# Kernel optimization log

Hardware: AMD Instinct MI355X
Metric: run time of the kernel (lower is better)

Reference implementation:

```python
import math
import jax
import jax.numpy as jnp
from jax import lax

D_MODEL = 2048
BATCH = 2
SEQ = 8192
DEPTH = 2
DEC_BATCH = 16
DEC_SEQ = 64
PAST_LEN = 4096

CHUNK = 64
Q_BLOCK = 128
N_MIXERS = 2
N_LAYERS_A = (DEPTH + N_MIXERS - 1) // N_MIXERS
N_LAYERS_B = DEPTH // N_MIXERS
HEAD_DIM = 128
N_HEADS_A = D_MODEL // HEAD_DIM
N_KV_A = 4
GROUP_A = N_HEADS_A // N_KV_A
N_IDX_HEADS = 16
IDX_DIM = 128
TOPK_MAX = 256
REL_BUCKETS = 32
REL_MAX_DIST = 128
N_HEADS_B = D_MODEL // HEAD_DIM
D_FF = 4 * D_MODEL
PLE_DIM = 256
LN_EPS = 1e-5
DEEPNORM_ALPHA = (2 * DEPTH) ** 0.25
DEEPNORM_BETA = (8 * DEPTH) ** -0.25
NEG_INF = -1e30
WIDTHS_A = (N_HEADS_A * HEAD_DIM, N_KV_A * HEAD_DIM, N_KV_A * HEAD_DIM,
            N_IDX_HEADS * IDX_DIM, IDX_DIM, N_IDX_HEADS)
SPLIT_A = [sum(WIDTHS_A[:i + 1]) for i in range(len(WIDTHS_A) - 1)]
D_IN_A = sum(WIDTHS_A)
D_IN_B = 3 * N_HEADS_B * HEAD_DIM


def layer_norm(x, g, b):
    xf = x.astype(jnp.float32)
    mu = jnp.mean(xf, axis=-1, keepdims=True)
    var = jnp.mean(jnp.square(xf - mu), axis=-1, keepdims=True)
    y = (xf - mu) * lax.rsqrt(var + LN_EPS)
    return (y * g.astype(jnp.float32) + b.astype(jnp.float32)).astype(x.dtype)


def t5_bucket(rel):
    nb = REL_BUCKETS // 2
    n = -rel
    ret = jnp.where(n < 0, nb, 0)
    n = jnp.abs(n)
    max_exact = nb // 2
    nf = jnp.maximum(n, 1).astype(jnp.float32)
    large = max_exact + (jnp.log(nf / max_exact) / math.log(REL_MAX_DIST / max_exact)
                         * (nb - max_exact)).astype(jnp.int32)
    large = jnp.minimum(large, nb - 1)
    return ret + jnp.where(n < max_exact, n, large)


def dsa_project(x, w_in):
    B, T, _ = x.shape
    q, k, v, qi, ki, wi = jnp.split(x @ w_in, SPLIT_A, axis=-1)
    q = q.reshape(B, T, N_KV_A, GROUP_A, HEAD_DIM)
    k = k.reshape(B, T, N_KV_A, HEAD_DIM)
    v = v.reshape(B, T, N_KV_A, HEAD_DIM)
    qi = qi.reshape(B, T, N_IDX_HEADS, IDX_DIM)
    return q, k, v, qi, ki, wi


def dsa_attend(q, qi, wi, q_pos, k_all, v_all, ki_all, topk, rel_bias):
    B, Tq = q.shape[0], q.shape[1]
    S = k_all.shape[1]
    rel = jax.nn.relu(jnp.einsum('bthd,bsd->bths', qi, ki_all).astype(jnp.float32) * IDX_DIM ** -0.5)
    w = wi.astype(jnp.float32) * N_IDX_HEADS ** -0.5
    score = jnp.einsum('bth,bths->bts', w, rel)
    k_pos = jnp.arange(S, dtype=jnp.int32)
    admissible = (k_pos[None, :] // CHUNK) <= (q_pos[:, None] // CHUNK)
    score = jnp.where(admissible[None], score, NEG_INF)
    _, idx = lax.top_k(score, topk)
    valid = (idx // CHUNK) <= (q_pos[None, :, None] // CHUNK)
    bidx = jnp.arange(B)[:, None, None]
    k_sel = k_all[bidx, idx]
    v_sel = v_all[bidx, idx]
    logits = jnp.einsum('btkgd,btskd->btkgs', q, k_sel).astype(jnp.float32) * HEAD_DIM ** -0.5
    bias = rel_bias[t5_bucket(idx - q_pos[None, :, None])].astype(jnp.float32)
    bias = bias.reshape(B, Tq, topk, N_KV_A, GROUP_A).transpose(0, 1, 3, 4, 2)
    logits = jnp.where(valid[:, :, None, None, :], logits + bias, NEG_INF)
    p = jax.nn.softmax(logits, axis=-1).astype(v_all.dtype)
    o = jnp.einsum('btkgs,btskd->btkgd', p, v_sel)
    return o.reshape(B, Tq, N_HEADS_A * HEAD_DIM)


def to_blocks(a):
    B, T = a.shape[0], a.shape[1]
    return a.reshape((B, T // Q_BLOCK, Q_BLOCK) + a.shape[2:]).swapaxes(0, 1)


def from_blocks(o):
    nblk, B = o.shape[0], o.shape[1]
    return o.swapaxes(0, 1).reshape((B, nblk * Q_BLOCK) + o.shape[3:])


def mixer_a_prompt(x, w_in, w_out, rel_bias):
    B, T, _ = x.shape
    q, k, v, qi, ki, wi = dsa_project(x, w_in)
    topk = min(TOPK_MAX, T // 4)
    starts = jnp.arange(T // Q_BLOCK, dtype=jnp.int32) * Q_BLOCK

    def one_block(args):
        qb, qib, wib, start = args
        q_pos = start + jnp.arange(Q_BLOCK, dtype=jnp.int32)
        return dsa_attend(qb, qib, wib, q_pos, k, v, ki, topk, rel_bias)

    o = from_blocks(lax.map(one_block, (to_blocks(q), to_blocks(qi), to_blocks(wi), starts)))
    return o @ w_out, k, v, ki


def mixer_a_sample(x, cache_k, cache_v, cache_ki, w_in, w_out, rel_bias):
    B, n, _ = x.shape
    P = cache_k.shape[1]
    q, k, v, qi, ki, wi = dsa_project(x, w_in)
    k_all = jnp.concatenate([cache_k, k], axis=1)
    v_all = jnp.concatenate([cache_v, v], axis=1)
    ki_all = jnp.concatenate([cache_ki, ki], axis=1)
    topk = min(TOPK_MAX, (P + n) // 4)
    q_pos = P + jnp.arange(n, dtype=jnp.int32)
    o = dsa_attend(q, qi, wi, q_pos, k_all, v_all, ki_all, topk, rel_bias)
    return o @ w_out, k, v, ki


def sb_project(x, w_in):
    B, T, _ = x.shape
    q, k, v = jnp.split(x @ w_in, 3, axis=-1)
    shp = (B, T, N_HEADS_B, HEAD_DIM)
    return q.reshape(shp), k.reshape(shp), v.reshape(shp)


def sb_attend(q, k_all, v_all, q_pos):
    B, Tq = q.shape[0], q.shape[1]
    S = k_all.shape[1]
    z = jnp.einsum('bthd,bshd->bhts', q, k_all).astype(jnp.float32) * HEAD_DIM ** -0.5
    k_pos = jnp.arange(S, dtype=jnp.int32)
    m = k_pos[None, :] < q_pos[:, None]
    log_1m = jnp.where(m, jax.nn.log_sigmoid(-z), 0.0)
    later = lax.cumsum(log_1m, axis=3, reverse=True) - log_1m
    a = jnp.where(m, jnp.exp(jax.nn.log_sigmoid(z) + later), 0.0).astype(v_all.dtype)
    o = jnp.einsum('bhts,bshd->bthd', a, v_all)
    return o.reshape(B, Tq, N_HEADS_B * HEAD_DIM)


def mixer_b_prompt(x, w_in, w_out):
    B, T, _ = x.shape
    q, k, v = sb_project(x, w_in)
    starts = jnp.arange(T // Q_BLOCK, dtype=jnp.int32) * Q_BLOCK

    def one_block(args):
        qb, start = args
        q_pos = start + jnp.arange(Q_BLOCK, dtype=jnp.int32)
        return sb_attend(qb, k, v, q_pos)

    o = from_blocks(lax.map(one_block, (to_blocks(q), starts)))
    return o @ w_out, k, v


def mixer_b_sample(x, cache_k, cache_v, w_in, w_out):
    B, n, _ = x.shape
    P = cache_k.shape[1]
    q, k, v = sb_project(x, w_in)
    k_all = jnp.concatenate([cache_k, k], axis=1)
    v_all = jnp.concatenate([cache_v, v], axis=1)
    q_pos = P + jnp.arange(n, dtype=jnp.int32)
    o = sb_attend(q, k_all, v_all, q_pos)
    return o @ w_out, k, v


def finish_layer(x, mix, p_i, ln1g, ln1b, ln2g, ln2b, wu, wd, wp, wg):
    x = layer_norm(DEEPNORM_ALPHA * x + mix, ln1g, ln1b)
    h = jnp.square(jax.nn.relu(x @ wu)) @ wd
    x = layer_norm(DEEPNORM_ALPHA * x + h, ln2g, ln2b)
    return x + jax.nn.sigmoid(x @ wg) * (p_i @ wp)


def setup_inputs(seed: int = 0) -> dict:
    key = jax.random.key(seed)
    ks = jax.random.split(key, 22)

    def nrm(k, shape, scale=1.0):
        return jax.random.normal(k, shape, jnp.float32) * scale

    hd_a = N_HEADS_A * HEAD_DIM
    hd_b = N_HEADS_B * HEAD_DIM
    return {
        'x_prompt': nrm(ks[0], (BATCH, SEQ, D_MODEL)),
        'x_sample': nrm(ks[1], (DEC_BATCH, DEC_SEQ, D_MODEL)),
        'cache_k_a': nrm(ks[2], (N_LAYERS_A, DEC_BATCH, PAST_LEN, N_KV_A, HEAD_DIM)),
        'cache_v_a': nrm(ks[3], (N_LAYERS_A, DEC_BATCH, PAST_LEN, N_KV_A, HEAD_DIM)),
        'cache_kidx_a': nrm(ks[4], (N_LAYERS_A, DEC_BATCH, PAST_LEN, IDX_DIM)),
        'cache_k_b': nrm(ks[5], (N_LAYERS_B, DEC_BATCH, PAST_LEN, N_HEADS_B, HEAD_DIM)),
        'cache_v_b': nrm(ks[6], (N_LAYERS_B, DEC_BATCH, PAST_LEN, N_HEADS_B, HEAD_DIM)),
        'p_prompt': nrm(ks[7], (DEPTH, BATCH, SEQ, PLE_DIM)),
        'p_sample': nrm(ks[8], (DEPTH, DEC_BATCH, DEC_SEQ, PLE_DIM)),
        'rel_bias': nrm(ks[9], (REL_BUCKETS, N_HEADS_A), 0.5),
        'w_in_a': nrm(ks[10], (N_LAYERS_A, D_MODEL, D_IN_A), D_MODEL ** -0.5),
        'w_out_a': nrm(ks[11], (N_LAYERS_A, hd_a, D_MODEL), DEEPNORM_BETA * hd_a ** -0.5),
        'w_in_b': nrm(ks[12], (N_LAYERS_B, D_MODEL, D_IN_B), D_MODEL ** -0.5),
        'w_out_b': nrm(ks[13], (N_LAYERS_B, hd_b, D_MODEL), DEEPNORM_BETA * hd_b ** -0.5),
        'ln1_g': 1.0 + nrm(ks[14], (DEPTH, D_MODEL), 0.01),
        'ln1_b': nrm(ks[15], (DEPTH, D_MODEL), 0.01),
        'ln2_g': 1.0 + nrm(ks[16], (DEPTH, D_MODEL), 0.01),
        'ln2_b': nrm(ks[17], (DEPTH, D_MODEL), 0.01),
        'w_up': nrm(ks[18], (DEPTH, D_MODEL, D_FF), D_MODEL ** -0.5),
        'w_down': nrm(ks[19], (DEPTH, D_FF, D_MODEL), DEEPNORM_BETA * D_FF ** -0.5),
        'w_ple': nrm(ks[20], (DEPTH, PLE_DIM, D_MODEL), PLE_DIM ** -0.5),
        'w_ple_gate': nrm(ks[21], (DEPTH, D_MODEL, D_MODEL), D_MODEL ** -0.5),
    }


def reference(x_prompt, x_sample, cache_k_a, cache_v_a, cache_kidx_a, cache_k_b, cache_v_b,
              p_prompt, p_sample, rel_bias, w_in_a, w_out_a, w_in_b, w_out_b,
              ln1_g, ln1_b, ln2_g, ln2_b, w_up, w_down, w_ple, w_ple_gate):
    xp, xs = x_prompt, x_sample
    ka_p, va_p, kia_p, kb_p, vb_p = [], [], [], [], []
    ka_s, va_s, kia_s, kb_s, vb_s = [], [], [], [], []
    for i in range(DEPTH):
        j = i // N_MIXERS
        if i % N_MIXERS == 0:
            mix_p, k_new, v_new, ki_new = mixer_a_prompt(xp, w_in_a[j], w_out_a[j], rel_bias)
            ka_p.append(k_new)
            va_p.append(v_new)
            kia_p.append(ki_new)
            mix_s, k_new, v_new, ki_new = mixer_a_sample(xs, cache_k_a[j], cache_v_a[j], cache_kidx_a[j],
                                                         w_in_a[j], w_out_a[j], rel_bias)
            ka_s.append(k_new)
            va_s.append(v_new)
            kia_s.append(ki_new)
        else:
            mix_p, k_new, v_new = mixer_b_prompt(xp, w_in_b[j], w_out_b[j])
            kb_p.append(k_new)
            vb_p.append(v_new)
            mix_s, k_new, v_new = mixer_b_sample(xs, cache_k_b[j], cache_v_b[j], w_in_b[j], w_out_b[j])
            kb_s.append(k_new)
            vb_s.append(v_new)
        xp = finish_layer(xp, mix_p, p_prompt[i], ln1_g[i], ln1_b[i], ln2_g[i], ln2_b[i],
                          w_up[i], w_down[i], w_ple[i], w_ple_gate[i])
        xs = finish_layer(xs, mix_s, p_sample[i], ln1_g[i], ln1_b[i], ln2_g[i], ln2_b[i],
                          w_up[i], w_down[i], w_ple[i], w_ple_gate[i])
    return (xp, xs,
            jnp.stack(ka_p), jnp.stack(va_p), jnp.stack(kia_p), jnp.stack(kb_p), jnp.stack(vb_p),
            jnp.stack(ka_s), jnp.stack(va_s), jnp.stack(kia_s), jnp.stack(kb_s), jnp.stack(vb_s))
```

## Files before the change

kernel.hip:

```cpp
#include <hip/hip_runtime.h>
#include <cstdio>
#include <cstdint>
#ifndef MK_PER_PHASE
#define MK_PER_PHASE 0
#endif
#ifndef MK_PH_MASK
#define MK_PH_MASK 0xffffffffu
#endif
constexpr int NWAVES = 8, NTHREADS = 512;
constexpr int DM = 2048, SEQ = 8192, MP = 16384, DECB = 16, DECS = 64, MS = 1024, MT = 17408, PAST = 4096, SALL = 4160;
constexpr int NINA = 5264, NINA_PAD = 5376, NINB = 6144, DFF = 8192, PLE = 256, HD = 128, KVW = 512, TOPK = 256;
constexpr float LN_EPS = 1e-5f, ALPHA = 1.41421356237309515f;
constexpr float QK_SCALE = 0.08838834764831845f;
constexpr float WI_SCALE = 0.25f * 0.08838834764831845f;
constexpr int NPH = 19;

constexpr size_t O_Y = 0;
constexpr size_t O_KAP = (size_t)MT * DM, O_VAP = O_KAP + (size_t)MP * KVW, O_KIP = O_VAP + (size_t)MP * KVW;
constexpr size_t O_KBP = O_KIP + (size_t)MP * HD, O_VBP = O_KBP + (size_t)MP * DM;
constexpr size_t O_KAS = O_VBP + (size_t)MP * DM, O_VAS = O_KAS + (size_t)MS * KVW, O_KIS = O_VAS + (size_t)MS * KVW;
constexpr size_t O_KBS = O_KIS + (size_t)MS * HD, O_VBS = O_KBS + (size_t)MS * DM, O_END = O_VBS + (size_t)MS * DM;
static_assert(O_END == 127008768, "d_out layout");

constexpr size_t MiB = 1u << 20;
constexpr size_t WS_CTL = 0, CTL_ZERO_BYTES = 1 * MiB;
constexpr size_t WS_WINA = 2 * MiB, WS_WOUTA = 23 * MiB, WS_WINB = 31 * MiB, WS_WOUTB = 55 * MiB, WS_WUP = 63 * MiB, WS_WDOWN = 127 * MiB, WS_WG = 191 * MiB, WS_WP = 207 * MiB;
constexpr size_t WS_PB = 210 * MiB, WS_XB = 228 * MiB, WS_X1B = 296 * MiB, WS_X2B = 364 * MiB, WS_QB = 432 * MiB, WS_OB = 500 * MiB, WS_QIB = 568 * MiB;
constexpr size_t WS_KAP = 636 * MiB, WS_VAP = 652 * MiB, WS_KAS = 668 * MiB, WS_VAS = 733 * MiB, WS_KIP = 798 * MiB, WS_KIS = 802 * MiB, WS_WI = 819 * MiB;
constexpr size_t WS_IDX = 821 * MiB, WS_CNT = 838 * MiB, WS_RES = 840 * MiB, WS_Y0 = 976 * MiB, WS_PW = 1112 * MiB, WS_H = 1248 * MiB;
constexpr size_t WS_SCP = 1248 * MiB  , WS_SCS = 1760 * MiB, WS_END = 1777 * MiB;
static_assert(WS_WINA + (size_t)NINA_PAD * DM * 2 <= WS_WOUTA && WS_PB + (size_t)2 * MT * PLE * 2 <= WS_XB && WS_XB + (size_t)MT * DM * 2 <= WS_X1B && WS_KAS + (size_t)DECB * SALL * KVW * 2 <= WS_VAS
              && WS_KIS + (size_t)DECB * SALL * HD * 2 <= WS_WI && WS_WI + (size_t)MT * 16 * 4 <= WS_IDX && WS_IDX + (size_t)MT * TOPK * 4 <= WS_CNT && WS_RES + (size_t)MT * DM * 4 <= WS_Y0
              && WS_H + (size_t)MT * DFF * 2 <= WS_SCS && WS_SCP + (size_t)MP * SEQ * 4 <= WS_SCS && WS_SCS + (size_t)MS * SALL * 4 <= WS_END, "d_ws map");
constexpr size_t D_VAP = (WS_VAP - WS_KAP) / 2, D_KAS = (WS_KAS - WS_KAP) / 2, D_VAS = (WS_VAS - WS_KAP) / 2, D_KIS = (WS_KIS - WS_KIP) / 2;
constexpr int CW_BAR = 4096;
constexpr int CW_QSC = 8192;

constexpr int RING_BYTES = 135168;
constexpr int LDSCTL_OFF = RING_BYTES, MISC_OFF = LDSCTL_OFF + 320;
constexpr int LDS_BYTES = 147456;
static_assert(MISC_OFF + 128 <= LDS_BYTES, "LDS map");

#define GAS __attribute__((address_space(1)))
#define LAS __attribute__((address_space(3)))
typedef unsigned short bf16;
typedef unsigned v4u __attribute__((ext_vector_type(4)));
typedef unsigned v2u __attribute__((ext_vector_type(2)));
typedef float f32x4 __attribute__((ext_vector_type(4)));
// ... 7 lines not shown
__device__ __forceinline__ float bf_lo(unsigned w) { return __uint_as_float(w << 16); }
__device__ __forceinline__ float bf_hi(unsigned w) { return __uint_as_float(w & 0xffff0000u); }
__device__ __forceinline__ float dot2bf(unsigned a, unsigned b, float c) { return __builtin_amdgcn_fdot2_f32_bf16(__builtin_bit_cast(bf16x2_t, a), __builtin_bit_cast(bf16x2_t, b), c, false); }
namespace pg8 {
#define PG8_LAS __attribute__((address_space(3)))
typedef unsigned short bf16_t;
typedef short bf16x8 __attribute__((ext_vector_type(8)));
typedef float f32x4 __attribute__((ext_vector_type(4)));
typedef unsigned u32x4 __attribute__((ext_vector_type(4)));
constexpr int BM = 256, BK = 64, HALF = 128, HTB = HALF * BK * 2  , STAGE_BYTES = 8 * HTB, NXCD = 8, WGM = 8;

__host__ __device__ __forceinline__ int lds_byte(int r, int c) { const int st = (r >> 4) * 2 + (c >> 5), rr = r & 15, cc = c & 31, ob = rr * 64 + cc * 2; return st * 1024 + (ob ^ (((ob >> 9) & 1) << 5)); }
__host__ __device__ __forceinline__ void stage_rc(int b, int& R, int& C) { const int st = b / 1024, sb = b % 1024, swz = sb ^ (((sb >> 9) & 1) << 5); R = (st >> 1) * 16 + swz / 64; C = (st & 1) * 32 + (swz % 64) / 2; }
__host__ __device__ __forceinline__ int perm32(int rho) { const int n = rho >> 4, i = rho & 15; return 8 * (i >> 2) + 4 * n + (i & 3); }

struct Unit { int pm, pn; };
struct Gemm { const bf16_t* A; const bf16_t* Bt; int M, N, K; };

struct StaticOrder {
    int nM, nN, nwg, G, c;
    __host__ __device__ void init(int M, int N, int G_, int c_) { nM = M / BM; nN = N / BM; nwg = nM * nN; G = G_; c = c_; }
    __host__ __device__ bool next(int i, Unit& u) const {
        const long L = (long)i * G + c; if (L >= nwg) return false;
        int wgid = (int)L; { const int q = nwg / NXCD, r = nwg % NXCD, xcd = wgid % NXCD, off = wgid / NXCD; wgid = (xcd < r ? xcd * (q + 1) : r * (q + 1) + (xcd - r) * q) + off; }
        const int nig = WGM * nN, gid = wgid / nig, fm = gid * WGM, gsz = (nM - fm) < WGM ? (nM - fm) : WGM;
        u.pm = fm + ((wgid % nig) % gsz); u.pn = (wgid % nig) / gsz; return true;
    }
    __device__ __forceinline__ void a_ready(const Unit&) const {}
    __device__ __forceinline__ void done(const Unit&) const {}
};

__device__ __forceinline__ unsigned cvt_pk_bf16(float lo, float hi) { unsigned r; asm volatile("v_cvt_pk_bf16_f32 %0, %1, %2" : "=v"(r) : "v"(lo), "v"(hi)); return r; }
typedef float f32x2 __attribute__((ext_vector_type(2)));
__device__ __forceinline__ void st_bf16x8(bf16_t* p, const f32x4& a, const f32x4& b) { u32x4 w; w.x = ::pk2(a[0], a[1]); w.y = ::pk2(a[2], a[3]); w.z = ::pk2(b[0], b[1]); w.w = ::pk2(b[2], b[3]); *(u32x4*)p = w; }
__device__ __forceinline__ void st_f32x8(float* p, const f32x4& a, const f32x4& b) { *(f32x4*)p = a; *(f32x4*)(p + 4) = b; }
#define PG8_EPI_LOOP(...) \
    _Pragma("unroll") for (int ai = 0; ai < 2; ++ai) _Pragma("unroll") for (int m = 0; m < 4; ++m) { const int row = u.pm * BM + ai * HALF + wr * 64 + m * 16 + fr; \
        _Pragma("unroll") for (int bj = 0; bj < 2; ++bj) { const int cl = bj * HALF + wc * 32 + 8 * fq; const f32x4 v0 = acc[ai][bj][m][0], v1 = acc[ai][bj][m][1]; __VA_ARGS__ } }
#define PG8_EPI_LOOP_F(...) \
    _Pragma("unroll") for (int ai = 0; ai < 2; ++ai) _Pragma("unroll") for (int m = 0; m < 4; ++m) { const int row = u.pm * BM + ai * HALF + wr * 64 + m * 16 + fr; \
        _Pragma("unroll") for (int bj = 0; bj < 2; ++bj) { const int cl = bj * HALF + wc * 32 + 8 * fq; const f32x4 v0 = acc[ai][bj][m][0], v1 = acc[ai][bj][m][1]; __VA_ARGS__ } asm volatile("" ::: "memory"); }
// ... 19 lines not shown
};
struct EpiInB {
    static constexpr bool PERM = true, AFTER_DRAIN = false;
    bf16_t* Q; float* out;
    __device__ __forceinline__ void operator()(const f32x4 (&acc)[2][2][4][2], const Unit& u, int wr, int wc, int fr, int fq) const {
        const int pn = u.pn; const bool samp = u.pm >= 64;
        PG8_EPI_LOOP(
            if (pn < 8) st_bf16x8(Q + (size_t)row * ::DM + pn * BM + cl, v0, v1);
            else { const bool isv = pn >= 16; const int c = (pn - (isv ? 16 : 8)) * BM + cl;
                float* of = out + (samp ? (isv ? ::O_VBS : ::O_KBS) + (size_t)(row - ::MP) * ::DM : (isv ? ::O_VBP : ::O_KBP) + (size_t)row * ::DM) + c; st_f32x8(of, v0, v1); }
        )
    }
};
struct EpiResid {
    static constexpr bool PERM = true, AFTER_DRAIN = false;
    const float* xa; const float* xb; float* RES;
    __device__ __forceinline__ void operator()(const f32x4 (&acc)[2][2][4][2], const Unit& u, int wr, int wc, int fr, int fq) const {
        const float* xin = (u.pm >= 64) ? xb : xa; const int pn = u.pn;
        PG8_EPI_LOOP_F(
            const size_t off = (size_t)row * ::DM + pn * BM + cl; const f32x4 x0 = *(const f32x4*)(xin + off), x1 = *(const f32x4*)(xin + off + 4);
            st_f32x8(RES + off, x0 * ::ALPHA + v0, x1 * ::ALPHA + v1);
        )
    }
};
struct EpiSqRelu {
    static constexpr bool PERM = true, AFTER_DRAIN = false;
    bf16_t* H;
    __device__ __forceinline__ void operator()(const f32x4 (&acc)[2][2][4][2], const Unit& u, int wr, int wc, int fr, int fq) const {
        const int pn = u.pn;
        PG8_EPI_LOOP(
            f32x4 a = __builtin_elementwise_max(v0, (f32x4){0.f, 0.f, 0.f, 0.f}), b = __builtin_elementwise_max(v1, (f32x4){0.f, 0.f, 0.f, 0.f});
            st_bf16x8(H + (size_t)row * ::DFF + pn * BM + cl, a * a, b * b);
        )
    }
};
struct EpiStoreF32 {
    static constexpr bool PERM = true, AFTER_DRAIN = false;
    float* C;
// ... 8 lines not shown
    __device__ __forceinline__ f32x4 sig(const f32x4& v) const { f32x4 r;
#pragma unroll
        for (int i = 0; i < 4; ++i) r[i] = __builtin_amdgcn_rcpf(1.0f + __expf(-v[i])); return r; }
    __device__ __forceinline__ void operator()(const f32x4 (&acc)[2][2][4][2], const Unit& u, int wr, int wc, int fr, int fq) const {
        const int pn = u.pn;
        PG8_EPI_LOOP_F(
            const size_t off = (size_t)row * ::DM + pn * BM + cl;
            const f32x4 y0 = *(const f32x4*)(X2 + off) + sig(v0) * *(const f32x4*)(PW + off), y1 = *(const f32x4*)(X2 + off + 4) + sig(v1) * *(const f32x4*)(PW + off + 4);
            st_f32x8(Y + off, y0, y1); if (YB) st_bf16x8(YB + off, y0, y1);
        )
    }
};
template <class Epi, class Sched, bool ALIGN_EPI = false, bool SP2 = false>
__device__ __forceinline__ void gemm_phase(PG8_LAS unsigned char* lds, const Gemm g, const Sched& S, const Epi& E) {
    const int tid = threadIdx.x, wid = __builtin_amdgcn_readfirstlane(tid >> 6), lane = tid & 63, wr = wid >> 2, wc = wid & 3, fr = lane & 15, fq = lane >> 4;
    const int K = g.K, nt = K / BK;
    unsigned voffA[2], voffB[2];
#pragma unroll
    for (int i = 0; i < 2; ++i) { int R, C; stage_rc(tid * 16 + i * 8192, R, C); const int Rb = Epi::PERM ? ((R & ~31) + perm32(R & 31)) : R;
        voffA[i] = (unsigned)(R * K + C) * 2u; voffB[i] = (unsigned)(Rb * K + C) * 2u; }
    const size_t kstep = (size_t)(BK * 2);
    const size_t hstep = (size_t)HALF * K * 2;
    const size_t tstep = 2 * hstep;
    const unsigned ldsw = (unsigned)wid * 1024u;
    const int aoff = lds_byte(wr * 64 + fr, fq * 8), boff = lds_byte(wc * 32 + fr, fq * 8);
#define PG8_SA(b, h) (((b) * 2 + (h)) * HTB)
#define PG8_SB(b, h) ((4 + (b) * 2 + (h)) * HTB)
#define PG8_STAGE(bufoff, gbase, voff) do { _Pragma("unroll") for (int _i = 0; _i < 2; ++_i) \
        __builtin_amdgcn_global_load_lds((const unsigned*)((const char*)(gbase) + (voff)[_i]), (PG8_LAS unsigned*)(lds + (bufoff) + ldsw + _i * 8192), 16, 0, 0); } while (0)
#define PG8_LDA(dst, b, h) do { _Pragma("unroll") for (int m = 0; m < 4; ++m) _Pragma("unroll") for (int k = 0; k < 2; ++k) dst[m][k] = *(const PG8_LAS bf16x8*)(lds + PG8_SA(b, h) + aoff + m * 2048 + k * 1024); } while (0)
#define PG8_LDB(dst, b, h) do { _Pragma("unroll") for (int n = 0; n < 2; ++n) _Pragma("unroll") for (int k = 0; k < 2; ++k) dst[n][k] = *(const PG8_LAS bf16x8*)(lds + PG8_SB(b, h) + boff + n * 2048 + k * 1024); } while (0)
// ... 3 lines not shown
#define PG8_WAIT_L(n) asm volatile("s_waitcnt lgkmcnt(" #n ")" ::: "memory")
#define PG8_BAR __builtin_amdgcn_s_barrier()
#define PG8_SCHED __builtin_amdgcn_sched_barrier(0)
    Unit cur, nxt; int ui = 0;
    if (!S.next(0, cur)) return;
    f32x4 acc[2][2][4][2];
#pragma unroll
    for (int a = 0; a < 2; ++a)
#pragma unroll
        for (int b = 0; b < 2; ++b)
#pragma unroll
            for (int m = 0; m < 4; ++m)
#pragma unroll
                for (int n = 0; n < 2; ++n) acc[a][b][m][n] = (f32x4){0.f, 0.f, 0.f, 0.f};
    bf16x8 At[4][2], B0[2][2], B1[2][2];
    const char* cA = (const char*)g.A + (size_t)cur.pm * tstep; const char* cB = (const char*)g.Bt + (size_t)cur.pn * tstep;
    S.a_ready(cur);
    if constexpr (SP2) {
        PG8_STAGE(PG8_SB(0, 0), cB, voffB); PG8_STAGE(PG8_SB(0, 1), cB + hstep, voffB); PG8_STAGE(PG8_SA(0, 0), cA, voffA); PG8_STAGE(PG8_SA(0, 1), cA + hstep, voffA);
        if (wr == 1) PG8_BAR;
        PG8_WAIT_V(2); PG8_BAR;
        PG8_STAGE(PG8_SB(1, 0), cB + kstep, voffB); PG8_STAGE(PG8_SA(1, 0), cA + kstep, voffA); PG8_STAGE(PG8_SB(1, 1), cB + hstep + kstep, voffB);
        PG8_WAIT_V(6); PG8_BAR;
    } else {
        PG8_STAGE(PG8_SB(0, 0), cB, voffB); PG8_STAGE(PG8_SA(0, 0), cA, voffA); PG8_STAGE(PG8_SB(0, 1), cB + hstep, voffB); PG8_STAGE(PG8_SA(0, 1), cA + hstep, voffA);
        if (wr == 1) PG8_BAR;
        PG8_WAIT_V(4); PG8_BAR;
        PG8_STAGE(PG8_SB(1, 0), cB + kstep, voffB); PG8_STAGE(PG8_SA(1, 0), cA + kstep, voffA); PG8_STAGE(PG8_SB(1, 1), cB + hstep + kstep, voffB);
        PG8_WAIT_V(6); PG8_BAR;
    }
    for (;;) {
        const bool has_next = S.next(ui + 1, nxt);
        const char* nA = has_next ? (const char*)g.A + (size_t)nxt.pm * tstep : cA; const char* nB = has_next ? (const char*)g.Bt + (size_t)nxt.pn * tstep : cB;
        for (int t = 0; t < nt; t += 2) {
            const bool last = (t == nt - 2);
            const char* a1 = cA + (size_t)(t + 1) * kstep;
            const char* a2 = last ? nA : cA + (size_t)(t + 2) * kstep; const char* b2 = last ? nB : cB + (size_t)(t + 2) * kstep;
            const char* a3 = a2 + kstep; const char* b3 = b2 + kstep;
            if (last && has_next) S.a_ready(nxt);
            if constexpr (SP2) {
            PG8_LDB(B0, 0, 0); PG8_LDB(B1, 0, 1); PG8_SCHED; PG8_LDA(At, 0, 0); PG8_STAGE(PG8_SA(1, 1), a1 + hstep, voffA);
            PG8_WAIT_V(8); PG8_WAIT_L(0); PG8_BAR; PG8_MMA(0, 0, At, B0); PG8_MMA(0, 1, At, B1); PG8_BAR; PG8_SCHED;
            PG8_LDA(At, 0, 1); PG8_STAGE(PG8_SB(0, 0), b2, voffB); PG8_STAGE(PG8_SB(0, 1), b2 + hstep, voffB); PG8_STAGE(PG8_SA(0, 0), a2, voffA);
            PG8_WAIT_V(8); PG8_WAIT_L(0); PG8_BAR; PG8_MMA(1, 0, At, B0); PG8_MMA(1, 1, At, B1); PG8_BAR; PG8_SCHED;
            PG8_LDB(B0, 1, 0); PG8_LDB(B1, 1, 1); PG8_SCHED; PG8_LDA(At, 1, 0); PG8_STAGE(PG8_SA(0, 1), a2 + hstep, voffA);
            PG8_WAIT_V(8); PG8_WAIT_L(0); PG8_BAR; PG8_MMA(0, 0, At, B0); PG8_MMA(0, 1, At, B1); PG8_BAR; PG8_SCHED;
            PG8_LDA(At, 1, 1); PG8_STAGE(PG8_SB(1, 0), b3, voffB); PG8_STAGE(PG8_SB(1, 1), b3 + hstep, voffB); PG8_STAGE(PG8_SA(1, 0), a3, voffA);
            PG8_WAIT_V(8); PG8_WAIT_L(0); PG8_BAR; PG8_MMA(1, 0, At, B0); PG8_MMA(1, 1, At, B1); PG8_BAR; PG8_SCHED;
// ... 105 lines not shown
            __builtin_amdgcn_fence(__ATOMIC_ACQUIRE, "agent");
            xb_add(&bar[XB_XGEN(b.x)], 1u);
            asm volatile("s_waitcnt vmcnt(0)" ::: "memory");
        } else {
            XB_SPIN(xb_ld(&bar[XB_XGEN(b.x)]) == gen, bar);
            __builtin_amdgcn_fence(__ATOMIC_ACQUIRE, "agent");
            asm volatile("s_waitcnt vmcnt(0)" ::: "memory");
        }
    }
    __syncthreads();
}
#ifndef MK_PROBE
#define MK_PROBE 0
#endif
#define NREP(bit) (((MK_PROBE >> (bit)) & 1) ? 2 : 1)
#define NREP2(b1, b2) ((((MK_PROBE >> (b1)) | (MK_PROBE >> (b2))) & 1) ? 2 : 1)
#ifndef MK_GATE_PART
#define MK_GATE_PART 3
#endif
typedef GAS unsigned gu32;
#define RLX_AGENT __ATOMIC_RELAXED, __HIP_MEMORY_SCOPE_AGENT
#define MFMA32(a, b, c) __builtin_amdgcn_mfma_f32_32x32x16_bf16((a), (b), (c), 0, 0, 0)

struct Ctx { LAS unsigned char* lds; volatile LAS unsigned* MISC; int tid, lane, wave, G, bx, gw, NGW; };
__device__ __forceinline__ int crow(int r, int hi) { return (r & 3) + 8 * (r >> 2) + 4 * hi; }

__device__ __forceinline__ void p0_transpose_item(const float* W, int K, int N, int NP, bf16* WT, LAS float* scr, int item, int lane) {
    const int nblk = NP / 32, kb = item / nblk, nb = item % nblk, k0 = 64 * kb, n0 = 32 * nb;
    const int nn = n0 + (lane & 31);
#pragma unroll 8
// ... 11 lines not shown
    const int nitems = (K / 64) * (NP / 32);
    for (int it = C.gw; it < nitems; it += C.NGW) p0_transpose_item(W, K, N, NP, WT, scr, it, C.lane);
}
__device__ __forceinline__ void cvt_job(const Ctx& C, const float* src, bf16* dst, int nseg, int seglen, size_t sstride, size_t dstride) {
    const int vps = seglen / 8; const long total = (long)nseg * vps; const long NGT = (long)C.G * NTHREADS;
    for (long i = (long)C.bx * NTHREADS + C.tid; i < total; i += NGT) { const int seg = (int)(i / vps), off = (int)(i % vps) * 8;
        const f32x4 a = *(const f32x4*)(src + seg * sstride + off), b = *(const f32x4*)(src + seg * sstride + off + 4);
        v4u o; o.x = pk2(a.x, a.y); o.y = pk2(a.z, a.w); o.z = pk2(b.x, b.y); o.w = pk2(b.z, b.w); *(v4u*)(dst + seg * dstride + off) = o; }
}

__device__ __forceinline__ float wave_sum(float v) {
#pragma unroll
    for (int o = 1; o < 64; o <<= 1) v += __shfl_xor(v, o);
    return v;
}
__device__ __forceinline__ void ln_phase(const Ctx& C, float* RES, bf16* XO, const float* g, const float* b) {
    for (int row = C.gw; row < MT; row += C.NGW) {
        f32x4* xr = (f32x4*)(RES + (size_t)row * DM) + C.lane;
        f32x4 v[8]; float s = 0.f;
#pragma unroll
        for (int j = 0; j < 8; ++j) { v[j] = xr[64 * j]; s += (v[j].x + v[j].y) + (v[j].z + v[j].w); }
        const float mean = wave_sum(s) * (1.f / DM); float s2 = 0.f;
#pragma unroll
        for (int j = 0; j < 8; ++j) { v[j] = v[j] - mean; s2 += (v[j].x * v[j].x + v[j].y * v[j].y) + (v[j].z * v[j].z + v[j].w * v[j].w); }
        const float rstd = 1.f / sqrtf(wave_sum(s2) * (1.f / DM) + LN_EPS);
        v2u* o8 = (v2u*)(XO + (size_t)row * DM) + C.lane;
#pragma unroll
        for (int j = 0; j < 8; ++j) { const f32x4 gg = ((const f32x4*)g)[C.lane + 64 * j], bb = ((const f32x4*)b)[C.lane + 64 * j]; const f32x4 y = v[j] * rstd * gg + bb;
            xr[64 * j] = y; v2u w; w.x = pk2(y.x, y.y); w.y = pk2(y.z, y.w); o8[64 * j] = w; }
    }
}

constexpr int SC_QPITCH = 4112, SC_NITEMS = 160 + 2304;
__device__ __forceinline__ void scores_phase(const Ctx& C, unsigned* qhead, const bf16* QIB, const bf16* KIP, const bf16* KIS, const float* WI, float* SCP, float* SCS) {
    const int q = C.lane & 31, hh = C.lane >> 5;
    for (;;) {
// ... 265 lines not shown
    unsigned char* ws = args.ws; unsigned* ctl = (unsigned*)(ws + WS_CTL); float* out = args.out;
    for (int u = C.tid; u < (LDS_BYTES - LDSCTL_OFF) / 4; u += NTHREADS) ((LAS unsigned*)(C.lds + LDSCTL_OFF))[u] = 0u;
    __syncthreads();
    XcdBarrier bar; bar.bar = ctl + CW_BAR; bar.x = 0; bar.st = nullptr;
    if (!MK_PER_PHASE) bar = xcd_barrier_post(ctl + CW_BAR, C.MISC + 8);
    const int lo = args.ph_lo, hi = args.ph_hi;
#define IN(k) (lo <= (k) && (k) < hi)
#define PH_ON(k) ((MK_PH_MASK >> (k)) & 1u)
#define SEAM(k) do { if (!MK_PER_PHASE && IN(k) && IN((k) + 1)) xcd_barrier(bar); } while (0)
    const float *x_prompt = args.in[0], *x_sample = args.in[1], *cache_k_a = args.in[2], *cache_v_a = args.in[3], *cache_kidx_a = args.in[4], *cache_k_b = args.in[5], *cache_v_b = args.in[6];
    const float *p_prompt = args.in[7], *p_sample = args.in[8], *rel_bias = args.in[9], *w_in_a = args.in[10], *w_out_a = args.in[11], *w_in_b = args.in[12], *w_out_b = args.in[13];
    const float *ln1_g = args.in[14], *ln1_b = args.in[15], *ln2_g = args.in[16], *ln2_b = args.in[17], *w_up = args.in[18], *w_down = args.in[19], *w_ple = args.in[20], *w_ple_gate = args.in[21];
    bf16 *WINA = (bf16*)(ws + WS_WINA), *WOUTA = (bf16*)(ws + WS_WOUTA), *WINB = (bf16*)(ws + WS_WINB), *WOUTB = (bf16*)(ws + WS_WOUTB), *WUP = (bf16*)(ws + WS_WUP), *WDOWN = (bf16*)(ws + WS_WDOWN), *WG = (bf16*)(ws + WS_WG), *WP = (bf16*)(ws + WS_WP);
    bf16 *PB = (bf16*)(ws + WS_PB), *XB = (bf16*)(ws + WS_XB), *X1B = (bf16*)(ws + WS_X1B), *X2B = (bf16*)(ws + WS_X2B), *QB = (bf16*)(ws + WS_QB), *OB = (bf16*)(ws + WS_OB), *QIB = (bf16*)(ws + WS_QIB);
    bf16 *KAP = (bf16*)(ws + WS_KAP), *VAP = (bf16*)(ws + WS_VAP), *KAS = (bf16*)(ws + WS_KAS), *VAS = (bf16*)(ws + WS_VAS), *KIP = (bf16*)(ws + WS_KIP), *KIS = (bf16*)(ws + WS_KIS), *HB = (bf16*)(ws + WS_H);
    float *WI = (float*)(ws + WS_WI), *RES = (float*)(ws + WS_RES), *Y0 = (float*)(ws + WS_Y0), *PW = (float*)(ws + WS_PW), *SCP = (float*)(ws + WS_SCP), *SCS = (float*)(ws + WS_SCS);
    int *IDX = (int*)(ws + WS_IDX), *CNT = (int*)(ws + WS_CNT);

    if (IN(0)) for (int rep_ = 0; rep_ < NREP(2); ++rep_) {
        transpose_job(C, w_in_a, DM, NINA, NINA_PAD, WINA); transpose_job(C, w_out_a, DM, DM, DM, WOUTA); transpose_job(C, w_in_b, DM, NINB, NINB, WINB); transpose_job(C, w_out_b, DM, DM, DM, WOUTB);
        for (int l = 0; l < 2; ++l) { transpose_job(C, w_up + (size_t)l * DM * DFF, DM, DFF, DFF, WUP + (size_t)l * DFF * DM); transpose_job(C, w_down + (size_t)l * DFF * DM, DFF, DM, DM, WDOWN + (size_t)l * DM * DFF);
            transpose_job(C, w_ple_gate + (size_t)l * DM * DM, DM, DM, DM, WG + (size_t)l * DM * DM); transpose_job(C, w_ple + (size_t)l * PLE * DM, PLE, DM, DM, WP + (size_t)l * DM * PLE); }
        cvt_job(C, x_prompt, XB, 1, MP * DM, 0, 0); cvt_job(C, x_sample, XB + (size_t)MP * DM, 1, MS * DM, 0, 0);
        for (int l = 0; l < 2; ++l) { cvt_job(C, p_prompt + (size_t)l * MP * PLE, PB + (size_t)l * MT * PLE, 1, MP * PLE, 0, 0); cvt_job(C, p_sample + (size_t)l * MS * PLE, PB + (size_t)l * MT * PLE + (size_t)MP * PLE, 1, MS * PLE, 0, 0); }
        cvt_job(C, cache_k_a, KAS, DECB, PAST * KVW, (size_t)PAST * KVW, (size_t)SALL * KVW); cvt_job(C, cache_v_a, VAS, DECB, PAST * KVW, (size_t)PAST * KVW, (size_t)SALL * KVW);
        cvt_job(C, cache_kidx_a, KIS, DECB, PAST * HD, (size_t)PAST * HD, (size_t)SALL * HD);
    }
    SEAM(0);
#define LAYER_BODY(l) do { \
        const int pb = (l == 0) ? 5 : 13; \
        if (l == 0) { \
            if (IN(1) && PH_ON(1)) { pg8::Gemm g{XB, WINA, MT, NINA_PAD, DM}; pg8::StaticOrder S; S.init(MT, NINA_PAD, C.G, C.bx); \
                pg8::EpiInA E{QB, QIB, KAP, KIP, WI, out}; \
                pg8::gemm_phase<pg8::EpiInA, pg8::StaticOrder, true, true>(C.lds, g, S, E); if (NREP(0) > 1) { pg8::gemm_phase<pg8::EpiInA, pg8::StaticOrder, true, true>(C.lds, g, S, E); } } \
            SEAM(1); \
            if (IN(2) && PH_ON(2)) for (int rep_ = 0; rep_ < NREP2(1, 4); ++rep_) scores_phase(C, ctl + CW_QSC + 64 * rep_, QIB, KIP, KIS, WI, SCP, SCS); \
            SEAM(2); \
            if (IN(3) && PH_ON(3)) for (int rep_ = 0; rep_ < NREP2(1, 5); ++rep_) select_phase(C, SCP, SCS, IDX, CNT); \
            SEAM(3); \
            if (IN(4) && PH_ON(4)) for (int rep_ = 0; rep_ < NREP2(1, 6); ++rep_) sattn_phase(C, rel_bias, QB, KAP, VAP, KAS, VAS, IDX, CNT, OB); \
            SEAM(4); \
        } else { \
            if (IN(11) && PH_ON(11)) { pg8::Gemm g{XB, WINB, MT, NINB, DM}; pg8::StaticOrder S; S.init(MT, NINB, C.G, C.bx); \
                pg8::EpiInB E{QB, out}; \
                pg8::gemm_phase<pg8::EpiInB, pg8::StaticOrder, true, true>(C.lds, g, S, E); if (NREP(0) > 1) { pg8::gemm_phase<pg8::EpiInB, pg8::StaticOrder, true, true>(C.lds, g, S, E); } } \
            SEAM(11); \
            if (IN(12) && PH_ON(12)) for (int rep_ = 0; rep_ < NREP(3); ++rep_) sbattn_phase(C, QB, out, cache_k_b, cache_v_b, OB); \
            SEAM(12); \
        } \
        if (IN(pb) && PH_ON(pb)) { pg8::Gemm g{OB, l == 0 ? WOUTA : WOUTB, MT, DM, DM}; pg8::StaticOrder S; S.init(MT, DM, C.G, C.bx); \
            pg8::EpiResid E{l == 0 ? x_prompt : Y0, l == 0 ? x_sample - (size_t)MP * DM : Y0, RES}; \
            pg8::gemm_phase<pg8::EpiResid, pg8::StaticOrder, true, true>(C.lds, g, S, E); if (NREP(0) > 1) { pg8::gemm_phase<pg8::EpiResid, pg8::StaticOrder, true, true>(C.lds, g, S, E); } } \
        SEAM(pb); \
        if (IN(pb + 1) && PH_ON(pb + 1)) ln_phase(C, RES, X1B, ln1_g + l * DM, ln1_b + l * DM); \
        SEAM(pb + 1); \
        if (IN(pb + 2) && PH_ON(pb + 2)) { pg8::Gemm g{X1B, WUP + (size_t)l * DFF * DM, MT, DFF, DM}; pg8::StaticOrder S; S.init(MT, DFF, C.G, C.bx); \
            pg8::EpiSqRelu E{HB}; \
            pg8::gemm_phase<pg8::EpiSqRelu, pg8::StaticOrder, true, true>(C.lds, g, S, E); if (NREP(0) > 1) { pg8::gemm_phase<pg8::EpiSqRelu, pg8::StaticOrder, true, true>(C.lds, g, S, E); } } \
        SEAM(pb + 2); \
        if (IN(pb + 3) && PH_ON(pb + 3)) { pg8::Gemm g{HB, WDOWN + (size_t)l * DM * DFF, MT, DM, DFF}; pg8::StaticOrder S; S.init(MT, DM, C.G, C.bx); \
            pg8::EpiResid E{RES, RES, RES}; \
            if (NREP(0) > 1) { pg8::EpiResid E2{RES, RES, PW}; pg8::gemm_phase<pg8::EpiResid, pg8::StaticOrder, true, true>(C.lds, g, S, E2); } pg8::gemm_phase<pg8::EpiResid, pg8::StaticOrder, true, true>(C.lds, g, S, E); } \
        SEAM(pb + 3); \
        if (IN(pb + 4) && PH_ON(pb + 4)) ln_phase(C, RES, X2B, ln2_g + l * DM, ln2_b + l * DM); \
        SEAM(pb + 4); \
        if (IN(pb + 5) && PH_ON(pb + 5)) { \
            if (MK_GATE_PART & 1) { int kple = PLE; asm volatile("" : "+s"(kple)); pg8::Gemm g{PB + (size_t)l * MT * PLE, WP + (size_t)l * DM * PLE, MT, DM, kple}; pg8::StaticOrder S; S.init(MT, DM, C.G, C.bx); \
              pg8::EpiStoreF32 E{PW}; \
              pg8::gemm_phase<pg8::EpiStoreF32, pg8::StaticOrder, true, true>(C.lds, g, S, E); if (NREP(0) > 1) { pg8::gemm_phase<pg8::EpiStoreF32, pg8::StaticOrder, true, true>(C.lds, g, S, E); } } \
            VM_WAIT(); __syncthreads(); \
            if (MK_GATE_PART & 2) { pg8::Gemm g{X2B, WG + (size_t)l * DM * DM, MT, DM, DM}; pg8::StaticOrder S; S.init(MT, DM, C.G, C.bx); \
              pg8::EpiGate E{RES, PW, l == 0 ? Y0 : out + O_Y, l == 0 ? XB : (bf16*)nullptr}; \
              pg8::gemm_phase<pg8::EpiGate, pg8::StaticOrder, true, true>(C.lds, g, S, E); if (NREP(0) > 1) { pg8::gemm_phase<pg8::EpiGate, pg8::StaticOrder, true, true>(C.lds, g, S, E); } } \
        } \
        SEAM(pb + 5); \
    } while (0)
    LAYER_BODY(0);
    LAYER_BODY(1);
#undef LAYER_BODY
#undef IN
#undef SEAM
}

extern "C" void kernel_launch(void* const* d_in, const int* in_sizes, int n_in, void* d_out, int out_size, void* d_ws, size_t ws_size, hipStream_t stream) {
    static int grid = 0;
    if (grid == 0) {
// ... 23 lines not shown
```

Before: 6.670 ms.

## Split-K the sample rows of out-proj and down-proj GEMMs, reduce in LayerNorm

The out-projection and MLP down-projection GEMMs now run the prompt rows as before, while the 1024 sample rows run as a separate split-K GEMM with 8 K-slices. Each slice writes fp32 partials to a new workspace buffer, and the LayerNorm phase sums the partials plus alpha times the residual for those rows. The aim is to raise parallelism for the small sample tile set, which otherwise leaves CUs idle in the tail of the persistent GEMM phase. In exchange it adds partial-buffer traffic of 8 times the sample activations and extra reads in the LayerNorm.

```diff
diff --git a/kernel.hip b/kernel.hip
--- a/kernel.hip
+++ b/kernel.hip
@@ -28,10 +28,10 @@
 constexpr size_t WS_PB = 210 * MiB, WS_XB = 228 * MiB, WS_X1B = 296 * MiB, WS_X2B = 364 * MiB, WS_QB = 432 * MiB, WS_OB = 500 * MiB, WS_QIB = 568 * MiB;
 constexpr size_t WS_KAP = 636 * MiB, WS_VAP = 652 * MiB, WS_KAS = 668 * MiB, WS_VAS = 733 * MiB, WS_KIP = 798 * MiB, WS_KIS = 802 * MiB, WS_WI = 819 * MiB;
 constexpr size_t WS_IDX = 821 * MiB, WS_CNT = 838 * MiB, WS_RES = 840 * MiB, WS_Y0 = 976 * MiB, WS_PW = 1112 * MiB, WS_H = 1248 * MiB;
-constexpr size_t WS_SCP = 1248 * MiB  , WS_SCS = 1760 * MiB, WS_END = 1777 * MiB;
+constexpr size_t WS_SCP = 1248 * MiB  , WS_SCS = 1760 * MiB, WS_PART = 1778 * MiB  , WS_END = 1842 * MiB;
 static_assert(WS_WINA + (size_t)NINA_PAD * DM * 2 <= WS_WOUTA && WS_PB + (size_t)2 * MT * PLE * 2 <= WS_XB && WS_XB + (size_t)MT * DM * 2 <= WS_X1B && WS_KAS + (size_t)DECB * SALL * KVW * 2 <= WS_VAS
               && WS_KIS + (size_t)DECB * SALL * HD * 2 <= WS_WI && WS_WI + (size_t)MT * 16 * 4 <= WS_IDX && WS_IDX + (size_t)MT * TOPK * 4 <= WS_CNT && WS_RES + (size_t)MT * DM * 4 <= WS_Y0
-              && WS_H + (size_t)MT * DFF * 2 <= WS_SCS && WS_SCP + (size_t)MP * SEQ * 4 <= WS_SCS && WS_SCS + (size_t)MS * SALL * 4 <= WS_END, "d_ws map");
+              && WS_H + (size_t)MT * DFF * 2 <= WS_SCS && WS_SCP + (size_t)MP * SEQ * 4 <= WS_SCS && WS_SCS + (size_t)MS * SALL * 4 <= WS_PART && WS_PART + (size_t)8 * MS * DM * 4 <= WS_END, "d_ws map");
 constexpr size_t D_VAP = (WS_VAP - WS_KAP) / 2, D_KAS = (WS_KAS - WS_KAP) / 2, D_VAS = (WS_VAS - WS_KAP) / 2, D_KIS = (WS_KIS - WS_KIP) / 2;
 constexpr int CW_BAR = 4096;
 constexpr int CW_QSC = 8192;
@@ -69,8 +69,8 @@
 __host__ __device__ __forceinline__ void stage_rc(int b, int& R, int& C) { const int st = b / 1024, sb = b % 1024, swz = sb ^ (((sb >> 9) & 1) << 5); R = (st >> 1) * 16 + swz / 64; C = (st & 1) * 32 + (swz % 64) / 2; }
 __host__ __device__ __forceinline__ int perm32(int rho) { const int n = rho >> 4, i = rho & 15; return 8 * (i >> 2) + 4 * n + (i & 3); }
 
-struct Unit { int pm, pn; };
-struct Gemm { const bf16_t* A; const bf16_t* Bt; int M, N, K; };
+struct Unit { int pm, pn, ks; };
+struct Gemm { const bf16_t* A; const bf16_t* Bt; int M, N, K, ld; };
 
 struct StaticOrder {
     int nM, nN, nwg, G, c;
@@ -79,7 +79,7 @@
         const long L = (long)i * G + c; if (L >= nwg) return false;
         int wgid = (int)L; { const int q = nwg / NXCD, r = nwg % NXCD, xcd = wgid % NXCD, off = wgid / NXCD; wgid = (xcd < r ? xcd * (q + 1) : r * (q + 1) + (xcd - r) * q) + off; }
         const int nig = WGM * nN, gid = wgid / nig, fm = gid * WGM, gsz = (nM - fm) < WGM ? (nM - fm) : WGM;
-        u.pm = fm + ((wgid % nig) % gsz); u.pn = (wgid % nig) / gsz; return true;
+        u.pm = fm + ((wgid % nig) % gsz); u.pn = (wgid % nig) / gsz; u.ks = 0; return true;
     }
     __device__ __forceinline__ void a_ready(const Unit&) const {}
     __device__ __forceinline__ void done(const Unit&) const {}
@@ -129,14 +129,28 @@
 };
 struct EpiResid {
     static constexpr bool PERM = true, AFTER_DRAIN = false;
-    const float* xa; const float* xb; float* RES;
+    const float* x; float* RES;
     __device__ __forceinline__ void operator()(const f32x4 (&acc)[2][2][4][2], const Unit& u, int wr, int wc, int fr, int fq) const {
-        const float* xin = (u.pm >= 64) ? xb : xa; const int pn = u.pn;
+        const int pn = u.pn;
         PG8_EPI_LOOP_F(
-            const size_t off = (size_t)row * ::DM + pn * BM + cl; const f32x4 x0 = *(const f32x4*)(xin + off), x1 = *(const f32x4*)(xin + off + 4);
+            const size_t off = (size_t)row * ::DM + pn * BM + cl; const f32x4 x0 = *(const f32x4*)(x + off), x1 = *(const f32x4*)(x + off + 4);
             st_f32x8(RES + off, x0 * ::ALPHA + v0, x1 * ::ALPHA + v1);
         )
     }
+};
+struct EpiPart {
+    static constexpr bool PERM = true, AFTER_DRAIN = false;
+    float* PART;
+    __device__ __forceinline__ void operator()(const f32x4 (&acc)[2][2][4][2], const Unit& u, int wr, int wc, int fr, int fq) const {
+        const int pn = u.pn; float* base = PART + (size_t)u.ks * ::MS * ::DM;
+        PG8_EPI_LOOP( st_f32x8(base + (size_t)(row - ::MP) * ::DM + pn * BM + cl, v0, v1); )
+    }
+};
+struct SplitOrder {
+    int G, c;
+    __device__ __forceinline__ bool next(int i, Unit& u) const { const int L = i * G + c; if (L >= 256) return false; u.pm = 64 + (L & 3); u.pn = (L >> 2) & 7; u.ks = L >> 5; return true; }
+    __device__ __forceinline__ void a_ready(const Unit&) const {}
+    __device__ __forceinline__ void done(const Unit&) const {}
 };
 struct EpiSqRelu {
     static constexpr bool PERM = true, AFTER_DRAIN = false;
@@ -175,7 +189,8 @@
 template <class Epi, class Sched, bool ALIGN_EPI = false, bool SP2 = false>
 __device__ __forceinline__ void gemm_phase(PG8_LAS unsigned char* lds, const Gemm g, const Sched& S, const Epi& E) {
     const int tid = threadIdx.x, wid = __builtin_amdgcn_readfirstlane(tid >> 6), lane = tid & 63, wr = wid >> 2, wc = wid & 3, fr = lane & 15, fq = lane >> 4;
-    const int K = g.K, nt = K / BK;
+    const int K = g.ld, nt = g.K / BK;
+    const size_t kslice = (size_t)g.K * 2;
     unsigned voffA[2], voffB[2];
 #pragma unroll
     for (int i = 0; i < 2; ++i) { int R, C; stage_rc(tid * 16 + i * 8192, R, C); const int Rb = Epi::PERM ? ((R & ~31) + perm32(R & 31)) : R;
@@ -209,7 +224,7 @@
 #pragma unroll
                 for (int n = 0; n < 2; ++n) acc[a][b][m][n] = (f32x4){0.f, 0.f, 0.f, 0.f};
     bf16x8 At[4][2], B0[2][2], B1[2][2];
-    const char* cA = (const char*)g.A + (size_t)cur.pm * tstep; const char* cB = (const char*)g.Bt + (size_t)cur.pn * tstep;
+    const char* cA = (const char*)g.A + (size_t)cur.pm * tstep + cur.ks * kslice; const char* cB = (const char*)g.Bt + (size_t)cur.pn * tstep + cur.ks * kslice;
     S.a_ready(cur);
     if constexpr (SP2) {
         PG8_STAGE(PG8_SB(0, 0), cB, voffB); PG8_STAGE(PG8_SB(0, 1), cB + hstep, voffB); PG8_STAGE(PG8_SA(0, 0), cA, voffA); PG8_STAGE(PG8_SA(0, 1), cA + hstep, voffA);
@@ -226,7 +241,7 @@
     }
     for (;;) {
         const bool has_next = S.next(ui + 1, nxt);
-        const char* nA = has_next ? (const char*)g.A + (size_t)nxt.pm * tstep : cA; const char* nB = has_next ? (const char*)g.Bt + (size_t)nxt.pn * tstep : cB;
+        const char* nA = has_next ? (const char*)g.A + (size_t)nxt.pm * tstep + nxt.ks * kslice : cA; const char* nB = has_next ? (const char*)g.Bt + (size_t)nxt.pn * tstep + nxt.ks * kslice : cB;
         for (int t = 0; t < nt; t += 2) {
             const bool last = (t == nt - 2);
             const char* a1 = cA + (size_t)(t + 1) * kstep;
@@ -362,6 +377,7 @@
 #define MK_PROBE 0
 #endif
 #define NREP(bit) (((MK_PROBE >> (bit)) & 1) ? 2 : 1)
+#define GEMM2X(call) do { call; if (NREP(0) > 1) { call; } } while (0)
 #define NREP2(b1, b2) ((((MK_PROBE >> (b1)) | (MK_PROBE >> (b2))) & 1) ? 2 : 1)
 #ifndef MK_GATE_PART
 #define MK_GATE_PART 3
@@ -403,12 +419,24 @@
     for (int o = 1; o < 64; o <<= 1) v += __shfl_xor(v, o);
     return v;
 }
-__device__ __forceinline__ void ln_phase(const Ctx& C, float* RES, bf16* XO, const float* g, const float* b) {
+__device__ __forceinline__ void ln_phase(const Ctx& C, float* RES, bf16* XO, const float* g, const float* b, const float* xs, const float* PART) {
     for (int row = C.gw; row < MT; row += C.NGW) {
         f32x4* xr = (f32x4*)(RES + (size_t)row * DM) + C.lane;
         f32x4 v[8]; float s = 0.f;
-#pragma unroll
-        for (int j = 0; j < 8; ++j) { v[j] = xr[64 * j]; s += (v[j].x + v[j].y) + (v[j].z + v[j].w); }
+        if (row < MP) {
+#pragma unroll
+            for (int j = 0; j < 8; ++j) v[j] = xr[64 * j];
+        } else {
+            const f32x4* xp = (const f32x4*)(xs + (size_t)row * DM) + C.lane;
+#pragma unroll
+            for (int j = 0; j < 8; ++j) v[j] = xp[64 * j] * ALPHA;
+#pragma unroll 2
+            for (int ks = 0; ks < 8; ++ks) { const f32x4* pp = (const f32x4*)(PART + ((size_t)ks * MS + (row - MP)) * DM) + C.lane;
+#pragma unroll
+                for (int j = 0; j < 8; ++j) v[j] += pp[64 * j]; }
+        }
+#pragma unroll
+        for (int j = 0; j < 8; ++j) s += (v[j].x + v[j].y) + (v[j].z + v[j].w);
         const float mean = wave_sum(s) * (1.f / DM); float s2 = 0.f;
 #pragma unroll
         for (int j = 0; j < 8; ++j) { v[j] = v[j] - mean; s2 += (v[j].x * v[j].x + v[j].y * v[j].y) + (v[j].z * v[j].z + v[j].w * v[j].w); }
@@ -704,7 +732,7 @@
     bf16 *WINA = (bf16*)(ws + WS_WINA), *WOUTA = (bf16*)(ws + WS_WOUTA), *WINB = (bf16*)(ws + WS_WINB), *WOUTB = (bf16*)(ws + WS_WOUTB), *WUP = (bf16*)(ws + WS_WUP), *WDOWN = (bf16*)(ws + WS_WDOWN), *WG = (bf16*)(ws + WS_WG), *WP = (bf16*)(ws + WS_WP);
     bf16 *PB = (bf16*)(ws + WS_PB), *XB = (bf16*)(ws + WS_XB), *X1B = (bf16*)(ws + WS_X1B), *X2B = (bf16*)(ws + WS_X2B), *QB = (bf16*)(ws + WS_QB), *OB = (bf16*)(ws + WS_OB), *QIB = (bf16*)(ws + WS_QIB);
     bf16 *KAP = (bf16*)(ws + WS_KAP), *VAP = (bf16*)(ws + WS_VAP), *KAS = (bf16*)(ws + WS_KAS), *VAS = (bf16*)(ws + WS_VAS), *KIP = (bf16*)(ws + WS_KIP), *KIS = (bf16*)(ws + WS_KIS), *HB = (bf16*)(ws + WS_H);
-    float *WI = (float*)(ws + WS_WI), *RES = (float*)(ws + WS_RES), *Y0 = (float*)(ws + WS_Y0), *PW = (float*)(ws + WS_PW), *SCP = (float*)(ws + WS_SCP), *SCS = (float*)(ws + WS_SCS);
+    float *WI = (float*)(ws + WS_WI), *RES = (float*)(ws + WS_RES), *Y0 = (float*)(ws + WS_Y0), *PW = (float*)(ws + WS_PW), *SCP = (float*)(ws + WS_SCP), *SCS = (float*)(ws + WS_SCS), *PART = (float*)(ws + WS_PART);
     int *IDX = (int*)(ws + WS_IDX), *CNT = (int*)(ws + WS_CNT);
 
     if (IN(0)) for (int rep_ = 0; rep_ < NREP(2); ++rep_) {
@@ -720,7 +748,7 @@
 #define LAYER_BODY(l) do { \
         const int pb = (l == 0) ? 5 : 13; \
         if (l == 0) { \
-            if (IN(1) && PH_ON(1)) { pg8::Gemm g{XB, WINA, MT, NINA_PAD, DM}; pg8::StaticOrder S; S.init(MT, NINA_PAD, C.G, C.bx); \
+            if (IN(1) && PH_ON(1)) { pg8::Gemm g{XB, WINA, MT, NINA_PAD, DM, DM}; pg8::StaticOrder S; S.init(MT, NINA_PAD, C.G, C.bx); \
                 pg8::EpiInA E{QB, QIB, KAP, KIP, WI, out}; \
                 pg8::gemm_phase<pg8::EpiInA, pg8::StaticOrder, true, true>(C.lds, g, S, E); if (NREP(0) > 1) { pg8::gemm_phase<pg8::EpiInA, pg8::StaticOrder, true, true>(C.lds, g, S, E); } } \
             SEAM(1); \
@@ -731,35 +759,40 @@
             if (IN(4) && PH_ON(4)) for (int rep_ = 0; rep_ < NREP2(1, 6); ++rep_) sattn_phase(C, rel_bias, QB, KAP, VAP, KAS, VAS, IDX, CNT, OB); \
             SEAM(4); \
         } else { \
-            if (IN(11) && PH_ON(11)) { pg8::Gemm g{XB, WINB, MT, NINB, DM}; pg8::StaticOrder S; S.init(MT, NINB, C.G, C.bx); \
+            if (IN(11) && PH_ON(11)) { pg8::Gemm g{XB, WINB, MT, NINB, DM, DM}; pg8::StaticOrder S; S.init(MT, NINB, C.G, C.bx); \
                 pg8::EpiInB E{QB, out}; \
                 pg8::gemm_phase<pg8::EpiInB, pg8::StaticOrder, true, true>(C.lds, g, S, E); if (NREP(0) > 1) { pg8::gemm_phase<pg8::EpiInB, pg8::StaticOrder, true, true>(C.lds, g, S, E); } } \
             SEAM(11); \
             if (IN(12) && PH_ON(12)) for (int rep_ = 0; rep_ < NREP(3); ++rep_) sbattn_phase(C, QB, out, cache_k_b, cache_v_b, OB); \
             SEAM(12); \
         } \
-        if (IN(pb) && PH_ON(pb)) { pg8::Gemm g{OB, l == 0 ? WOUTA : WOUTB, MT, DM, DM}; pg8::StaticOrder S; S.init(MT, DM, C.G, C.bx); \
-            pg8::EpiResid E{l == 0 ? x_prompt : Y0, l == 0 ? x_sample - (size_t)MP * DM : Y0, RES}; \
-            pg8::gemm_phase<pg8::EpiResid, pg8::StaticOrder, true, true>(C.lds, g, S, E); if (NREP(0) > 1) { pg8::gemm_phase<pg8::EpiResid, pg8::StaticOrder, true, true>(C.lds, g, S, E); } } \
+        if (IN(pb) && PH_ON(pb)) { \
+            { pg8::Gemm g{OB, l == 0 ? WOUTA : WOUTB, MP, DM, DM, DM}; pg8::StaticOrder S; S.init(MP, DM, C.G, C.bx); pg8::EpiResid E{l == 0 ? x_prompt : Y0, RES}; \
+              GEMM2X((pg8::gemm_phase<pg8::EpiResid, pg8::StaticOrder, true, true>(C.lds, g, S, E))); } \
+            { int ksl = 256; asm volatile("" : "+s"(ksl)); pg8::Gemm g{OB, l == 0 ? WOUTA : WOUTB, MT, DM, ksl, DM}; pg8::SplitOrder S{C.G, C.bx}; pg8::EpiPart E{PART}; \
+              GEMM2X((pg8::gemm_phase<pg8::EpiPart, pg8::SplitOrder, true, true>(C.lds, g, S, E))); } } \
         SEAM(pb); \
-        if (IN(pb + 1) && PH_ON(pb + 1)) ln_phase(C, RES, X1B, ln1_g + l * DM, ln1_b + l * DM); \
+        if (IN(pb + 1) && PH_ON(pb + 1)) ln_phase(C, RES, X1B, ln1_g + l * DM, ln1_b + l * DM, l == 0 ? x_sample - (size_t)MP * DM : Y0, PART); \
         SEAM(pb + 1); \
-        if (IN(pb + 2) && PH_ON(pb + 2)) { pg8::Gemm g{X1B, WUP + (size_t)l * DFF * DM, MT, DFF, DM}; pg8::StaticOrder S; S.init(MT, DFF, C.G, C.bx); \
+        if (IN(pb + 2) && PH_ON(pb + 2)) { pg8::Gemm g{X1B, WUP + (size_t)l * DFF * DM, MT, DFF, DM, DM}; pg8::StaticOrder S; S.init(MT, DFF, C.G, C.bx); \
             pg8::EpiSqRelu E{HB}; \
-            pg8::gemm_phase<pg8::EpiSqRelu, pg8::StaticOrder, true, true>(C.lds, g, S, E); if (NREP(0) > 1) { pg8::gemm_phase<pg8::EpiSqRelu, pg8::StaticOrder, true, true>(C.lds, g, S, E); } } \
+            GEMM2X((pg8::gemm_phase<pg8::EpiSqRelu, pg8::StaticOrder, true, true>(C.lds, g, S, E))); } \
         SEAM(pb + 2); \
-        if (IN(pb + 3) && PH_ON(pb + 3)) { pg8::Gemm g{HB, WDOWN + (size_t)l * DM * DFF, MT, DM, DFF}; pg8::StaticOrder S; S.init(MT, DM, C.G, C.bx); \
-            pg8::EpiResid E{RES, RES, RES}; \
-            if (NREP(0) > 1) { pg8::EpiResid E2{RES, RES, PW}; pg8::gemm_phase<pg8::EpiResid, pg8::StaticOrder, true, true>(C.lds, g, S, E2); } pg8::gemm_phase<pg8::EpiResid, pg8::StaticOrder, true, true>(C.lds, g, S, E); } \
+        if (IN(pb + 3) && PH_ON(pb + 3)) { \
+            { pg8::Gemm g{HB, WDOWN + (size_t)l * DM * DFF, MP, DM, DFF, DFF}; pg8::StaticOrder S; S.init(MP, DM, C.G, C.bx); pg8::EpiResid E{RES, RES}; \
+              if (NREP(0) > 1) { pg8::EpiResid E2{RES, PW}; pg8::gemm_phase<pg8::EpiResid, pg8::StaticOrder, true, true>(C.lds, g, S, E2); } \
+              pg8::gemm_phase<pg8::EpiResid, pg8::StaticOrder, true, true>(C.lds, g, S, E); } \
+            { int ksl = 1024; asm volatile("" : "+s"(ksl)); pg8::Gemm g{HB, WDOWN + (size_t)l * DM * DFF, MT, DM, ksl, DFF}; pg8::SplitOrder S{C.G, C.bx}; pg8::EpiPart E{PART}; \
+              GEMM2X((pg8::gemm_phase<pg8::EpiPart, pg8::SplitOrder, true, true>(C.lds, g, S, E))); } } \
         SEAM(pb + 3); \
-        if (IN(pb + 4) && PH_ON(pb + 4)) ln_phase(C, RES, X2B, ln2_g + l * DM, ln2_b + l * DM); \
+        if (IN(pb + 4) && PH_ON(pb + 4)) ln_phase(C, RES, X2B, ln2_g + l * DM, ln2_b + l * DM, RES, PART); \
         SEAM(pb + 4); \
         if (IN(pb + 5) && PH_ON(pb + 5)) { \
-            if (MK_GATE_PART & 1) { int kple = PLE; asm volatile("" : "+s"(kple)); pg8::Gemm g{PB + (size_t)l * MT * PLE, WP + (size_t)l * DM * PLE, MT, DM, kple}; pg8::StaticOrder S; S.init(MT, DM, C.G, C.bx); \
+            if (MK_GATE_PART & 1) { int kple = PLE; asm volatile("" : "+s"(kple)); pg8::Gemm g{PB + (size_t)l * MT * PLE, WP + (size_t)l * DM * PLE, MT, DM, kple, PLE}; pg8::StaticOrder S; S.init(MT, DM, C.G, C.bx); \
               pg8::EpiStoreF32 E{PW}; \
               pg8::gemm_phase<pg8::EpiStoreF32, pg8::StaticOrder, true, true>(C.lds, g, S, E); if (NREP(0) > 1) { pg8::gemm_phase<pg8::EpiStoreF32, pg8::StaticOrder, true, true>(C.lds, g, S, E); } } \
             VM_WAIT(); __syncthreads(); \
-            if (MK_GATE_PART & 2) { pg8::Gemm g{X2B, WG + (size_t)l * DM * DM, MT, DM, DM}; pg8::StaticOrder S; S.init(MT, DM, C.G, C.bx); \
+            if (MK_GATE_PART & 2) { pg8::Gemm g{X2B, WG + (size_t)l * DM * DM, MT, DM, DM, DM}; pg8::StaticOrder S; S.init(MT, DM, C.G, C.bx); \
               pg8::EpiGate E{RES, PW, l == 0 ? Y0 : out + O_Y, l == 0 ? XB : (bf16*)nullptr}; \
               pg8::gemm_phase<pg8::EpiGate, pg8::StaticOrder, true, true>(C.lds, g, S, E); if (NREP(0) > 1) { pg8::gemm_phase<pg8::EpiGate, pg8::StaticOrder, true, true>(C.lds, g, S, E); } } \
         } \
```

Result: faster. 6.458 ms (-3.2%).
